# Optimization experiments

Hardware: AMD Instinct MI355X
Metric: run time of the kernel (lower is better)

Reference implementation:

```python
"""Hybrid bidirectional encoder layer (parallel gated branches), applied to two request groups with shared weights.

Inputs:
  x_prompt (BATCH, SEQ, D_MODEL), x_sample (DEC_BATCH, DEC_SEQ, D_MODEL)
  norm_pre, norm_post (DEPTH, D_MODEL)            RMSNorm gains (sandwich norm)
  w_in (DEPTH, D_MODEL, IN_WIDTH)                 single combined input projection
  w_pool_group (DEPTH, 4, POOL_GROUP, POOL_GROUP) per-group linear maps of the pooling mixer
  pool_scale (DEPTH, POOL_WIDTH)                  per-channel scale of the pooling mixer
  w_pool_proj (DEPTH, POOL_WIDTH, D_MODEL)        pooling branch -> D_MODEL
  attn_sink (DEPTH, N_HEADS)                      per-head sink logits
  w_attn_proj (DEPTH, ATTN_WIDTH, D_MODEL)        attention branch -> D_MODEL
  w_out (DEPTH, D_MODEL, D_MODEL)                 output projection after the gated merge
Outputs: (y_prompt (BATCH, SEQ, D_MODEL), y_sample (DEC_BATCH, DEC_SEQ, D_MODEL))
"""
import jax, jax.numpy as jnp
from jax import lax
import numpy as np

D_MODEL = 1024
BATCH = 16
SEQ = 2048
DEPTH = 1
DEC_BATCH = 4
DEC_SEQ = 8192

N_HEADS = 16
N_KV_HEADS = 4
HEAD_DIM = 64
ATTN_WIDTH = N_HEADS * HEAD_DIM
KV_WIDTH = N_KV_HEADS * HEAD_DIM
WINDOW = 128
BLOCK = 128
ROPE_THETA = 10000.0
POOL_WIDTH = D_MODEL
POOL_WINDOWS = (2, 4, 8, 16)
N_POOL_GROUPS = 4
POOL_GROUP = POOL_WIDTH // N_POOL_GROUPS
N_BRANCHES = 2
RMS_EPS = 1e-6
NEG_INF = -1e30
IN_WIDTH = 2 * POOL_WIDTH + 2 * ATTN_WIDTH + 2 * KV_WIDTH + N_BRANCHES * D_MODEL


def rmsnorm(x, g):
    xf = x.astype(jnp.float32)
    y = xf * lax.rsqrt(jnp.mean(xf * xf, axis=-1, keepdims=True) + RMS_EPS) * g.astype(jnp.float32)
    return y.astype(x.dtype)


def rope(x, pos):
    half = HEAD_DIM // 2
    inv = ROPE_THETA ** (-jnp.arange(half, dtype=jnp.float32) / half)
    ang = pos.astype(jnp.float32)[:, None] * inv[None, :]
    cos = jnp.cos(ang)[None, :, None, :]
    sin = jnp.sin(ang)[None, :, None, :]
    xf = x.astype(jnp.float32)
    x1, x2 = xf[..., :half], xf[..., half:]
    out = jnp.concatenate([x1 * cos - x2 * sin, x2 * cos + x1 * sin], axis=-1)
    return out.astype(x.dtype)


def multiscale_pool(u):
    B, S, _ = u.shape
    uf = u.astype(jnp.float32).reshape(B, S, N_POOL_GROUPS, POOL_GROUP)
    c = jnp.concatenate([jnp.zeros((B, 1, N_POOL_GROUPS, POOL_GROUP), jnp.float32),
                         jnp.cumsum(uf, axis=1)], axis=1)
    t = jnp.arange(S)
    outs = []
    for g, w in enumerate(POOL_WINDOWS):
        lo = jnp.clip(t - w // 2, 0, S)
        hi = jnp.clip(t - w // 2 + w, 0, S)
        cg = c[:, :, g]
        mean = (cg[:, hi] - cg[:, lo]) / (hi - lo).astype(jnp.float32)[None, :, None]
        outs.append(mean)
    return jnp.stack(outs, axis=2) - uf


def windowed_attention(q, k, v, sink):
    B, S = q.shape[0], q.shape[1]
    nb = S // BLOCK
    G = N_HEADS // N_KV_HEADS
    span = BLOCK + 2 * WINDOW
    qg = jnp.moveaxis(q.reshape(B, nb, BLOCK, N_KV_HEADS, G, HEAD_DIM), 1, 0)
    pad = ((0, 0), (WINDOW, WINDOW), (0, 0), (0, 0))
    kp = jnp.pad(k, pad)
    vp = jnp.pad(v, pad)
    rel = jnp.arange(BLOCK)[:, None] - (jnp.arange(span)[None, :] - WINDOW)
    band = jnp.abs(rel) <= WINDOW
    scale = HEAD_DIM ** -0.5
    sink_b = sink.astype(jnp.float32).reshape(1, N_KV_HEADS, G, 1, 1)

    def one_block(args):
        qb, i = args
        start = i * BLOCK
        kb = lax.dynamic_slice_in_dim(kp, start, span, axis=1)
        vb = lax.dynamic_slice_in_dim(vp, start, span, axis=1)
        kpos = start - WINDOW + jnp.arange(span)
        valid = band & ((kpos >= 0) & (kpos < S))[None, :]
        s = jnp.einsum('bqhgd,bkhd->bhgqk', qb, kb).astype(jnp.float32) * scale
        s = jnp.where(valid, s, NEG_INF)
        logits = jnp.concatenate([s, jnp.broadcast_to(sink_b, s.shape[:-1] + (1,))], axis=-1)
        p = jax.nn.softmax(logits, axis=-1)[..., :span]
        return jnp.einsum('bhgqk,bkhd->bqhgd', p.astype(vb.dtype), vb)

    o = lax.map(one_block, (qg, jnp.arange(nb)))
    return jnp.moveaxis(o, 0, 1).reshape(B, S, ATTN_WIDTH)


def encoder_layer(x, norm_pre, w_in, w_pool_group, pool_scale, w_pool_proj,
                  attn_sink, w_attn_proj, w_out, norm_post):
    B, S, _ = x.shape
    h = rmsnorm(x, norm_pre)
    z = h @ w_in
    cuts = np.cumsum([POOL_WIDTH, POOL_WIDTH, ATTN_WIDTH, KV_WIDTH, KV_WIDTH, ATTN_WIDTH]).tolist()
    pool_u, pool_g, q, k, v, attn_g, merge = jnp.split(z, cuts, axis=-1)

    pooled = multiscale_pool(pool_u).astype(x.dtype)
    pb = jnp.einsum('bsgc,gcd->bsgd', pooled, w_pool_group).reshape(B, S, POOL_WIDTH)
    pb = pb * pool_scale * jax.nn.silu(pool_g)

    pos = jnp.arange(S)
    q = rope(q.reshape(B, S, N_HEADS, HEAD_DIM), pos)
    k = rope(k.reshape(B, S, N_KV_HEADS, HEAD_DIM), pos)
    v = v.reshape(B, S, N_KV_HEADS, HEAD_DIM)
    ab = windowed_attention(q, k, v, attn_sink) * jax.nn.silu(attn_g)

    gates = jax.nn.sigmoid(merge.astype(jnp.float32)).astype(x.dtype)
    gate_pool, gate_attn = gates[..., :D_MODEL], gates[..., D_MODEL:]
    m = gate_pool * (pb @ w_pool_proj) + gate_attn * (ab @ w_attn_proj)
    out = m @ w_out
    return x + rmsnorm(out, norm_post)


def setup_inputs(seed: int = 0) -> dict:
    key = jax.random.key(seed)
    ks = jax.random.split(key, 12)
    f32 = jnp.float32
    nrm = lambda k, shape, s: jax.random.normal(k, shape, f32) * s
    return {
        "x_prompt": nrm(ks[0], (BATCH, SEQ, D_MODEL), 1.0),
        "x_sample": nrm(ks[1], (DEC_BATCH, DEC_SEQ, D_MODEL), 1.0),
        "norm_pre": 1.0 + nrm(ks[2], (DEPTH, D_MODEL), 0.05),
        "w_in": nrm(ks[3], (DEPTH, D_MODEL, IN_WIDTH), D_MODEL ** -0.5),
        "w_pool_group": nrm(ks[4], (DEPTH, N_POOL_GROUPS, POOL_GROUP, POOL_GROUP), POOL_GROUP ** -0.5),
        "pool_scale": 1.0 + nrm(ks[5], (DEPTH, POOL_WIDTH), 0.1),
        "w_pool_proj": nrm(ks[6], (DEPTH, POOL_WIDTH, D_MODEL), POOL_WIDTH ** -0.5),
        "attn_sink": nrm(ks[7], (DEPTH, N_HEADS), 1.0),
        "w_attn_proj": nrm(ks[8], (DEPTH, ATTN_WIDTH, D_MODEL), ATTN_WIDTH ** -0.5),
        "w_out": nrm(ks[9], (DEPTH, D_MODEL, D_MODEL), D_MODEL ** -0.5),
        "norm_post": 1.0 + nrm(ks[10], (DEPTH, D_MODEL), 0.05),
    }


def reference(x_prompt, x_sample, norm_pre, w_in, w_pool_group, pool_scale, w_pool_proj,
              attn_sink, w_attn_proj, w_out, norm_post):
    y_prompt = x_prompt
    y_sample = x_sample
    for l in range(DEPTH):
        y_prompt = encoder_layer(y_prompt, norm_pre[l], w_in[l], w_pool_group[l], pool_scale[l],
                                 w_pool_proj[l], attn_sink[l], w_attn_proj[l], w_out[l], norm_post[l])
        y_sample = encoder_layer(y_sample, norm_pre[l], w_in[l], w_pool_group[l], pool_scale[l],
                                 w_pool_proj[l], attn_sink[l], w_attn_proj[l], w_out[l], norm_post[l])
    return (y_prompt, y_sample)
```

## Files before the change

kernel.hip:

```cpp
#include <hip/hip_runtime.h>
#include <cstdio>
#include <cstdint>

#define LAS __attribute__((address_space(3)))
#define GAS __attribute__((address_space(1)))
typedef unsigned short bf16_t;
typedef short bf16x8 __attribute__((ext_vector_type(8)));
typedef short s16x4 __attribute__((ext_vector_type(4)));
typedef float f32x4 __attribute__((ext_vector_type(4)));
typedef float f32x16 __attribute__((ext_vector_type(16)));
typedef unsigned u32x4 __attribute__((ext_vector_type(4)));
typedef unsigned u32x2 __attribute__((ext_vector_type(2)));
typedef float f32x2_t __attribute__((ext_vector_type(2)));
typedef __bf16 bf16x2_t __attribute__((ext_vector_type(2)));

constexpr int DM = 1024, INW = 6656, NTOK = 65536, CHT = 32768  , NCHUNK = 2;
constexpr float RMS_EPS = 1e-6f;
constexpr float LOG2E = 1.4426950408889634f;
constexpr float QSCALE = 0.125f * LOG2E;

__device__ __forceinline__ unsigned cvtpk(float lo, float hi) { f32x2_t v = {lo, hi}; bf16x2_t b = __builtin_convertvector(v, bf16x2_t); return __builtin_bit_cast(unsigned, b); }
__device__ __forceinline__ float bf_lo(unsigned u) { return __uint_as_float(u << 16); }
__device__ __forceinline__ float bf_hi(unsigned u) { return __uint_as_float(u & 0xffff0000u); }
__device__ __forceinline__ float fexp(float x) { return __builtin_amdgcn_exp2f(x * LOG2E); }
// ... 72 lines not shown
        PG8_WAIT_V(6); PG8_BAR;
    }
    for (;;) {
        const bool has_next = S.next(ui + 1, nxt);
        const char* nA = has_next ? (const char*)g.A + (size_t)nxt.pm * tstepA + (size_t)nxt.pn * pnstepA : cA; const char* nB = has_next ? (const char*)g.Bt + (size_t)nxt.pn * tstepB : cB;
        for (int t = 0; t < nt; t += 2) {
            if constexpr (Epi::HAS_MID) { if (t == (nt >> 1)) E.mid(acc, cur, wr, wc, fr, fq); }
            const bool last = (t == nt - 2);
            const char* a1 = cA + (size_t)(t + 1) * kstep;
            const char* a2 = last ? nA : cA + (size_t)(t + 2) * kstep; const char* b2 = last ? nB : cB + (size_t)(t + 2) * kstep;
            const char* a3 = a2 + kstep; const char* b3 = b2 + kstep;
            if constexpr (SP2) {
            PG8_LDB(B0, 0, 0); PG8_LDB(B1, 0, 1); PG8_SCHED; PG8_LDA(At, 0, 0); PG8_STAGE(PG8_SA(1, 1), a1 + hstepA, voffA);
            PG8_WAIT_V(8); PG8_WAIT_L(0); PG8_BAR; PG8_MMA(0, 0, At, B0); PG8_MMA(0, 1, At, B1); PG8_BAR; PG8_SCHED;
            PG8_LDA(At, 0, 1); PG8_STAGE(PG8_SB(0, 0), b2, voffB); PG8_STAGE(PG8_SB(0, 1), b2 + hstepB, voffB); PG8_STAGE(PG8_SA(0, 0), a2, voffA);
            PG8_WAIT_V(8); PG8_WAIT_L(0); PG8_BAR; PG8_MMA(1, 0, At, B0); PG8_MMA(1, 1, At, B1); PG8_BAR; PG8_SCHED;
            PG8_LDB(B0, 1, 0); PG8_LDB(B1, 1, 1); PG8_SCHED; PG8_LDA(At, 1, 0); PG8_STAGE(PG8_SA(0, 1), a2 + hstepA, voffA);
            PG8_WAIT_V(8); PG8_WAIT_L(0); PG8_BAR; PG8_MMA(0, 0, At, B0); PG8_MMA(0, 1, At, B1); PG8_BAR; PG8_SCHED;
            PG8_LDA(At, 1, 1); PG8_STAGE(PG8_SB(1, 0), b3, voffB); PG8_STAGE(PG8_SB(1, 1), b3 + hstepB, voffB); PG8_STAGE(PG8_SA(1, 0), a3, voffA);
            PG8_WAIT_V(8); PG8_WAIT_L(0); PG8_BAR; PG8_MMA(1, 0, At, B0); PG8_MMA(1, 1, At, B1); PG8_BAR; PG8_SCHED;
            } else {
            PG8_LDB(B0, 0, 0); PG8_SCHED; PG8_LDA(At, 0, 0); PG8_STAGE(PG8_SA(1, 1), a1 + hstepA, voffA);
            PG8_WAIT_L(8); PG8_BAR; PG8_WAIT_L(0); PG8_MMA(0, 0, At, B0); PG8_BAR; PG8_SCHED;
            PG8_LDB(B1, 0, 1); PG8_STAGE(PG8_SB(0, 0), b2, voffB);
            PG8_BAR; PG8_WAIT_L(0); PG8_MMA(0, 1, At, B1); PG8_BAR;
            PG8_LDA(At, 0, 1); PG8_STAGE(PG8_SA(0, 0), a2, voffA);
            PG8_BAR; PG8_WAIT_L(0); PG8_MMA(1, 0, At, B0); PG8_BAR; PG8_SCHED;
            PG8_STAGE(PG8_SB(0, 1), b2 + hstepB, voffB);
            PG8_WAIT_V(6); PG8_BAR; PG8_MMA(1, 1, At, B1); PG8_BAR;
            PG8_LDB(B0, 1, 0); PG8_SCHED; PG8_LDA(At, 1, 0); PG8_STAGE(PG8_SA(0, 1), a2 + hstepA, voffA);
            PG8_WAIT_L(8); PG8_BAR; PG8_WAIT_L(0); PG8_MMA(0, 0, At, B0); PG8_BAR; PG8_SCHED;
            PG8_LDB(B1, 1, 1); PG8_STAGE(PG8_SB(1, 0), b3, voffB);
            PG8_BAR; PG8_WAIT_L(0); PG8_MMA(0, 1, At, B1); PG8_BAR;
            PG8_LDA(At, 1, 1); PG8_STAGE(PG8_SA(1, 0), a3, voffA);
            PG8_BAR; PG8_WAIT_L(0); PG8_MMA(1, 0, At, B0); PG8_BAR; PG8_SCHED;
            PG8_STAGE(PG8_SB(1, 1), b3 + hstepB, voffB);
            PG8_WAIT_V(6); PG8_BAR; PG8_MMA(1, 1, At, B1); PG8_BAR;
            }
        }
        if constexpr (ALIGN_EPI) { if (wr == 0) PG8_BAR; }
        if constexpr (!Epi::AFTER_DRAIN) { E(acc, cur, wr, wc, fr, fq); }
        if (!has_next) break;
#pragma unroll
        for (int a = 0; a < 2; ++a)
#pragma unroll
            for (int b = 0; b < 2; ++b)
#pragma unroll
                for (int m = 0; m < 4; ++m)
#pragma unroll
                    for (int n = 0; n < 2; ++n) acc[a][b][m][n] = (f32x4){0.f, 0.f, 0.f, 0.f};
        cur = nxt; cA = nA; cB = nB; ++ui;
        if constexpr (ALIGN_EPI) { if (wr == 1) PG8_BAR; }
    }
    PG8_WAIT_V(0);
    if constexpr (!ALIGN_EPI) { if (wr == 0) PG8_BAR; }
    PG8_BAR;
    if constexpr (Epi::AFTER_DRAIN) { E.fused(acc, cur, wr, wc, fr, fq, lds, wid, lane); }
#undef PG8_SA
#undef PG8_SB
#undef PG8_STAGE
#undef PG8_LDA
#undef PG8_LDB
#undef PG8_MMA
#undef PG8_WAIT_V
#undef PG8_WAIT_L
#undef PG8_BAR
#undef PG8_SCHED
}

struct EpiZ {
    static constexpr bool PERM = true, AFTER_DRAIN = false, HAS_MID = false;
    bf16_t *U, *A2, *Q, *KT, *VT, *RHO, *GA; const float *rstd, *pscale, *ropec, *ropes; int S, pad;
    __device__ __forceinline__ void operator()(const f32x4 (&acc)[2][2][4][2], const Unit& u, int wr, int wc, int fr, int fq) const {
        { int t_ = threadIdx.x; asm volatile("" : "+v"(t_)); fr = t_ & 15; fq = (t_ >> 4) & 3; }
        const int pn = u.pn, rowb = u.pm * BM + wr * 64 + fr, cl = wc * 32 + 8 * fq;
        float rs[2][4];
#pragma unroll
        for (int ai = 0; ai < 2; ++ai)
#pragma unroll
            for (int m = 0; m < 4; ++m) rs[ai][m] = rstd[rowb + ai * HALF + m * 16];
        if (pn < 4 || pn == 13) {
#pragma unroll
            for (int ai = 0; ai < 2; ++ai)
#pragma unroll
                for (int m = 0; m < 4; ++m) { const int r = rowb + ai * HALF + m * 16; const float s = rs[ai][m];
#pragma unroll
                    for (int bj = 0; bj < 2; ++bj) { const f32x4 v0 = acc[ai][bj][m][0] * s, v1 = acc[ai][bj][m][1] * s;
                        u32x4 w; w.x = cvtpk(v0[0], v0[1]); w.y = cvtpk(v0[2], v0[3]); w.z = cvtpk(v1[0], v1[1]); w.w = cvtpk(v1[2], v1[3]);
                        bf16_t* dst;
                        if (pn < 4) dst = U + (size_t)r * DM + pn * BM + bj * HALF + cl;
                        else { const int hk = bj * 2 + (wc >> 1), dh = wc & 1; dst = VT + ((size_t)(((r >> 6) * 4 + hk) * 2 + dh) * 64 + (r & 63)) * 32 + fq * 8; }
                        *(u32x4*)dst = w; } }
        } else if (pn < 8 || (pn >= 14 && pn < 18)) {
            const bool pg = pn < 8; const int cb = pg ? (pn - 4) * BM : (pn - 14) * BM;
            f32x4 ps[2][2];
#pragma unroll
            for (int bj = 0; bj < 2; ++bj)
#pragma unroll
                for (int n = 0; n < 2; ++n) ps[bj][n] = pg ? *(const f32x4*)(pscale + cb + bj * HALF + cl + 4 * n) : (f32x4){1.f, 1.f, 1.f, 1.f};
#pragma unroll
            for (int ai = 0; ai < 2; ++ai)
#pragma unroll
                for (int m = 0; m < 4; ++m) { const int r = rowb + ai * HALF + m * 16; const float s = rs[ai][m];
#pragma unroll
                    for (int bj = 0; bj < 2; ++bj) { f32x4 v0 = acc[ai][bj][m][0] * s, v1 = acc[ai][bj][m][1] * s;
#pragma unroll
                        for (int e = 0; e < 4; ++e) { v0[e] = silu_f(v0[e]) * ps[bj][0][e]; v1[e] = silu_f(v1[e]) * ps[bj][1][e]; }
                        u32x4 w; w.x = cvtpk(v0[0], v0[1]); w.y = cvtpk(v0[2], v0[3]); w.z = cvtpk(v1[0], v1[1]); w.w = cvtpk(v1[2], v1[3]);
                        *(u32x4*)(A2 + (size_t)r * 2048 + (pg ? 0 : 1024) + cb + bj * HALF + cl) = w; } }
        } else if (pn < 13) {
            const bool isq = pn < 12; const int i0 = 16 * (wc & 1) + 4 * fq; const float sc = isq ? QSCALE : 1.f;
#pragma unroll
            for (int ai = 0; ai < 2; ++ai)
#pragma unroll
                for (int m = 0; m < 4; ++m) { const int r = rowb + ai * HALF + m * 16; const float s = rs[ai][m] * sc; const int pos = r & (S - 1);
                    const f32x4 cs = *(const f32x4*)(ropec + pos * 32 + i0), sn = *(const f32x4*)(ropes + pos * 32 + i0);
#pragma unroll
                    for (int bj = 0; bj < 2; ++bj) { const f32x4 x1 = acc[ai][bj][m][0] * s, x2 = acc[ai][bj][m][1] * s;
                        const f32x4 o1 = x1 * cs - x2 * sn, o2 = x2 * cs + x1 * sn;
                        u32x4 w; w.x = cvtpk(o1[0], o1[1]); w.y = cvtpk(o1[2], o1[3]); w.z = cvtpk(o2[0], o2[1]); w.w = cvtpk(o2[2], o2[3]);
                        bf16_t* dst;
                        if (isq) dst = Q + (size_t)r * DM + (pn - 8) * BM + bj * HALF + cl;
                        else { const int hk = bj * 2 + (wc >> 1), ch = 4 * (wc & 1) + fq; dst = KT + ((size_t)(((r >> 6) * 4 + hk) * 8 + ch) * 64 + (r & 63)) * 8; }
                        *(u32x4*)dst = w; } }
        } else {
            const int cb = (pn - 18) * HALF;
#pragma unroll
            for (int ai = 0; ai < 2; ++ai)
#pragma unroll
                for (int m = 0; m < 4; ++m) { const int r = rowb + ai * HALF + m * 16; const float s = rs[ai][m];
#pragma unroll
                    for (int bj = 0; bj < 2; ++bj) { const f32x4 a = acc[ai][bj][m][0] * s, b = acc[ai][bj][m][1] * s; float ga[4], rho[4];
#pragma unroll
                        for (int e = 0; e < 4; ++e) { const float ea = fexp(-fminf(fmaxf(a[e], -30.f), 30.f)), eb = fexp(-fminf(fmaxf(b[e], -30.f), 30.f));
                            ga[e] = __builtin_amdgcn_rcpf(1.f + eb); rho[e] = (1.f + eb) * __builtin_amdgcn_rcpf(1.f + ea); }
                        const size_t off = (size_t)r * DM + cb + bj * 64 + wc * 16 + fq * 4;
                        u32x2 wr_, wg_; wr_.x = cvtpk(rho[0], rho[1]); wr_.y = cvtpk(rho[2], rho[3]); wg_.x = cvtpk(ga[0], ga[1]); wg_.y = cvtpk(ga[2], ga[3]);
                        *(u32x2*)(RHO + off) = wr_; *(u32x2*)(GA + off) = wg_; } }
        }
    }
};
struct EpiPB {
    static constexpr bool PERM = true, AFTER_DRAIN = false, HAS_MID = false;
    bf16_t* A2;
    __device__ __forceinline__ void operator()(const f32x4 (&acc)[2][2][4][2], const Unit& u, int wr, int wc, int fr, int fq) const {
        { int t_ = threadIdx.x; asm volatile("" : "+v"(t_)); fr = t_ & 15; fq = (t_ >> 4) & 3; }
        const int rowb = u.pm * BM + wr * 64 + fr, col0 = u.pn * BM + wc * 32 + 8 * fq;
#pragma unroll
        for (int ai = 0; ai < 2; ++ai)
#pragma unroll
            for (int m = 0; m < 4; ++m) { bf16_t* rowp = A2 + (size_t)(rowb + ai * HALF + m * 16) * 2048 + col0;
#pragma unroll
                for (int bj = 0; bj < 2; ++bj) { const u32x4 g = *(const u32x4*)(rowp + bj * HALF); const f32x4 v0 = acc[ai][bj][m][0], v1 = acc[ai][bj][m][1];
                    u32x4 w; w.x = cvtpk(v0[0] * bf_lo(g.x), v0[1] * bf_hi(g.x)); w.y = cvtpk(v0[2] * bf_lo(g.y), v0[3] * bf_hi(g.y));
                    w.z = cvtpk(v1[0] * bf_lo(g.z), v1[1] * bf_hi(g.z)); w.w = cvtpk(v1[2] * bf_lo(g.w), v1[3] * bf_hi(g.w));
                    *(u32x4*)(rowp + bj * HALF) = w; }
                if (m & 1) asm volatile("" ::: "memory"); }
    }
};
struct EpiM {
    static constexpr bool PERM = true, AFTER_DRAIN = false, HAS_MID = true;
    const bf16_t *RHO, *GA; bf16_t* Mo;
    __device__ __forceinline__ void mid(f32x4 (&acc)[2][2][4][2], const Unit& u, int wr, int wc, int fr, int fq) const {
        { int t_ = threadIdx.x; asm volatile("" : "+v"(t_)); fr = t_ & 15; fq = (t_ >> 4) & 3; }
        const int rowb = u.pm * BM + wr * 64 + fr, col0 = u.pn * BM + wc * 32 + 8 * fq;
#pragma unroll
        for (int ai = 0; ai < 2; ++ai)
#pragma unroll
            for (int m = 0; m < 4; ++m) { const bf16_t* rowp = RHO + (size_t)(rowb + ai * HALF + m * 16) * DM + col0;
#pragma unroll
                for (int bj = 0; bj < 2; ++bj) { const u32x4 g = *(const u32x4*)(rowp + bj * HALF);
                    acc[ai][bj][m][0] *= (f32x4){bf_lo(g.x), bf_hi(g.x), bf_lo(g.y), bf_hi(g.y)}; acc[ai][bj][m][1] *= (f32x4){bf_lo(g.z), bf_hi(g.z), bf_lo(g.w), bf_hi(g.w)}; }
                if (m & 1) asm volatile("" ::: "memory"); }
    }
    __device__ __forceinline__ void operator()(const f32x4 (&acc)[2][2][4][2], const Unit& u, int wr, int wc, int fr, int fq) const {
        { int t_ = threadIdx.x; asm volatile("" : "+v"(t_)); fr = t_ & 15; fq = (t_ >> 4) & 3; }
        const int rowb = u.pm * BM + wr * 64 + fr, col0 = u.pn * BM + wc * 32 + 8 * fq;
#pragma unroll
        for (int ai = 0; ai < 2; ++ai)
#pragma unroll
            for (int m = 0; m < 4; ++m) { const size_t ro = (size_t)(rowb + ai * HALF + m * 16) * DM + col0;
#pragma unroll
                for (int bj = 0; bj < 2; ++bj) { const u32x4 g = *(const u32x4*)(GA + ro + bj * HALF); const f32x4 v0 = acc[ai][bj][m][0], v1 = acc[ai][bj][m][1];
                    u32x4 w; w.x = cvtpk(v0[0] * bf_lo(g.x), v0[1] * bf_hi(g.x)); w.y = cvtpk(v0[2] * bf_lo(g.y), v0[3] * bf_hi(g.y));
                    w.z = cvtpk(v1[0] * bf_lo(g.z), v1[1] * bf_hi(g.z)); w.w = cvtpk(v1[2] * bf_lo(g.w), v1[3] * bf_hi(g.w));
                    *(u32x4*)(Mo + ro + bj * HALF) = w; }
                if (m & 1) asm volatile("" ::: "memory"); }
    }
};
struct EpiF32 {
    static constexpr bool PERM = false, AFTER_DRAIN = false, HAS_MID = false;
    float* C; int ldc, pad;
    __device__ __forceinline__ void operator()(const f32x4 (&acc)[2][2][4][2], const Unit& u, int wr, int wc, int fr, int fq) const {
        { int t_ = threadIdx.x; asm volatile("" : "+v"(t_)); fr = t_ & 15; fq = (t_ >> 4) & 3; }
        const int row0 = u.pm * BM + wr * 64 + fr, col0 = u.pn * BM + wc * 32 + 4 * fq;
#pragma unroll
        for (int ai = 0; ai < 2; ++ai)
#pragma unroll
            for (int m = 0; m < 4; ++m) { float* rowp = C + (size_t)(row0 + ai * HALF + m * 16) * ldc + col0;
#pragma unroll
                for (int bj = 0; bj < 2; ++bj)
#pragma unroll
                    for (int n = 0; n < 2; ++n) *(f32x4*)(rowp + bj * HALF + n * 16) = acc[ai][bj][m][n]; }
    }
};
}

namespace att {
constexpr int SLOT = 8192, LDS_K = 0, LDS_V = 5 * SLOT, LDS_WS = 10 * SLOT, LDS_OST = LDS_WS + 8 * 256, LDS_END = LDS_OST + 8 * 4096;
__device__ __forceinline__ int crow(int r, int hi) { return (r & 3) + 8 * (r >> 2) + 4 * hi; }
__device__ __forceinline__ s16x4 vtr(const LAS unsigned char* p) { typedef short v4i16_t __attribute__((ext_vector_type(4))); return __builtin_bit_cast(s16x4, __builtin_amdgcn_ds_read_tr16_b64_v4i16((LAS v4i16_t*)p)); }

template <int THRL>
__device__ __forceinline__ void attn_unit(LAS unsigned char* shm, int row0  , int S, int hk, int qb,
                                          const bf16_t* Q, const bf16_t* KT, const bf16_t* VT, bf16_t* A2, const float* sink) {
    int tid_ = threadIdx.x; asm volatile("" : "+v"(tid_));
    const int tid = tid_, lane = tid & 63, r32 = lane & 31, hi = lane >> 5, wid = __builtin_amdgcn_readfirstlane(tid >> 6);
    const int hq = hk * 4 + (wid & 3), qh = 2 * qb + (wid >> 2), ntile = S >> 6, T0 = row0 >> 6;
#pragma unroll
    for (int s = 0; s < 5; ++s) { const int tile = qb - 2 + s;
        if (tile >= 0 && tile < ntile) {
            const u32x4 kv = *(const u32x4*)((const char*)KT + ((size_t)((T0 + tile) * 4 + hk) << 13) + tid * 16);
            const u32x4 vv = *(const u32x4*)((const char*)VT + ((size_t)((T0 + tile) * 4 + hk) << 13) + tid * 16);
            *(LAS u32x4*)(shm + LDS_K + s * SLOT + tid * 16) = kv; *(LAS u32x4*)(shm + LDS_V + s * SLOT + tid * 16) = vv; } }
    const size_t qrow = (size_t)(row0 + qh * 32 + r32);
    bf16x8 qr[4];
#pragma unroll
    for (int s = 0; s < 4; ++s) qr[s] = *(const bf16x8*)(Q + qrow * DM + hq * 64 + s * 16 + hi * 8);
    LAS float* wsf = (LAS float*)(shm + LDS_WS) + wid * 64;
    float mhat = sink[hq] * LOG2E, l_reg = (hi == 0) ? 1.f : 0.f;
    f32x16 o[2]; o[0] = f32x16{}; o[1] = f32x16{};
    __syncthreads();
    const LAS unsigned char* vb0 = shm + LDS_V + ((lane >> 4) & 1) * 32 + (lane & 3) * 8 + (4 * hi + ((lane & 15) >> 2)) * 64;
    for (int i = 0; i < 9; ++i) {
        const int ht = qh - 4 + i;
        if (ht < 0 || ht >= 2 * ntile) continue;
        const int slot = (ht >> 1) - (qb - 2), half = ht & 1;
        const LAS unsigned char* kp = shm + LDS_K + slot * SLOT + half * 512 + hi * 1024 + r32 * 16;
        f32x16 p;
#pragma unroll
        for (int r = 0; r < 16; ++r) p[r] = -mhat;
#pragma unroll
        for (int s = 0; s < 4; ++s) { const bf16x8 kf = *(const LAS bf16x8*)(kp + s * 2048); p = __builtin_amdgcn_mfma_f32_32x32x16_bf16(kf, qr[s], p, 0, 0, 0); }
        if (i == 0) {
#pragma unroll
            for (int r = 0; r < 16; ++r) if (crow(r, hi) < r32) p[r] = -INFINITY;
        }
        if (i == 8) {
#pragma unroll
            for (int r = 0; r < 16; ++r) if (crow(r, hi) > r32) p[r] = -INFINITY;
        }
        float rm = fmaxf(fmaxf(p[0], p[1]), fmaxf(p[2], p[3]));
#pragma unroll
        for (int r = 4; r < 16; r += 4) rm = fmaxf(rm, fmaxf(fmaxf(p[r], p[r + 1]), fmaxf(p[r + 2], p[r + 3])));
        { auto rr = __builtin_amdgcn_permlane32_swap(__float_as_uint(rm), __float_as_uint(rm), false, false); rm = fmaxf(__uint_as_float(rr[0]), __uint_as_float(rr[1])); }
        if (__any(rm > (float)THRL)) {
            const float dl = fmaxf(rm, 0.f); mhat += dl;
#pragma unroll
            for (int r = 0; r < 16; ++r) p[r] -= dl;
            const float f = __builtin_amdgcn_exp2f(-dl); l_reg *= f;
            if (hi == 0) wsf[r32] = f;
            asm volatile("s_waitcnt lgkmcnt(0)" ::: "memory");
#pragma unroll
            for (int r = 0; r < 16; ++r) { const float fr_ = wsf[crow(r, hi)]; o[0][r] *= fr_; o[1][r] *= fr_; }
            asm volatile("s_waitcnt lgkmcnt(0)" ::: "memory");
        }
        float sacc = 0.f;
#pragma unroll
        for (int r = 0; r < 16; ++r) { p[r] = __builtin_amdgcn_exp2f(p[r]); sacc += p[r]; }
        l_reg += sacc;
        u32x4 pw0, pw1;
        pw0.x = cvtpk(p[0], p[1]); pw0.y = cvtpk(p[2], p[3]); pw0.z = cvtpk(p[4], p[5]); pw0.w = cvtpk(p[6], p[7]);
        pw1.x = cvtpk(p[8], p[9]); pw1.y = cvtpk(p[10], p[11]); pw1.z = cvtpk(p[12], p[13]); pw1.w = cvtpk(p[14], p[15]);
        const bf16x8 pa0 = __builtin_bit_cast(bf16x8, pw0), pa1 = __builtin_bit_cast(bf16x8, pw1);
        const LAS unsigned char* vb = vb0 + slot * SLOT + half * 2048;
#pragma unroll
        for (int dh = 0; dh < 2; ++dh) {
            const s16x4 l0 = vtr(vb + dh * 4096), h0 = vtr(vb + dh * 4096 + 512), l1 = vtr(vb + dh * 4096 + 1024), h1 = vtr(vb + dh * 4096 + 1536);
            const bf16x8 v0 = (bf16x8){l0[0], l0[1], l0[2], l0[3], h0[0], h0[1], h0[2], h0[3]}, v1 = (bf16x8){l1[0], l1[1], l1[2], l1[3], h1[0], h1[1], h1[2], h1[3]};
            o[dh] = __builtin_amdgcn_mfma_f32_32x32x16_bf16(pa0, v0, o[dh], 0, 0, 0);
            o[dh] = __builtin_amdgcn_mfma_f32_32x32x16_bf16(pa1, v1, o[dh], 0, 0, 0);
        }
    }
    { auto rr = __builtin_amdgcn_permlane32_swap(__float_as_uint(l_reg), __float_as_uint(l_reg), false, false); l_reg = __uint_as_float(rr[0]) + __uint_as_float(rr[1]); }
    if (hi == 0) wsf[32 + r32] = l_reg;
    asm volatile("s_waitcnt lgkmcnt(0)" ::: "memory");
    LAS bf16_t* stg = (LAS bf16_t*)(shm + LDS_OST) + wid * 2048;
#pragma unroll
    for (int r = 0; r < 16; ++r) { const int orow = crow(r, hi); const float rl = __builtin_amdgcn_rcpf(wsf[32 + orow]);
        stg[orow * 64 + r32] = (bf16_t)(cvtpk(o[0][r] * rl, 0.f) & 0xffffu); stg[orow * 64 + 32 + r32] = (bf16_t)(cvtpk(o[1][r] * rl, 0.f) & 0xffffu); }
    asm volatile("s_waitcnt lgkmcnt(0)" ::: "memory");
    bf16_t* orow0 = A2 + (size_t)(row0 + qh * 32) * 2048 + 1024 + hq * 64;
#pragma unroll
    for (int i = 0; i < 4; ++i) { const int row = i * 8 + (lane >> 3), ch = lane & 7; const u32x4 v = *(const LAS u32x4*)(stg + row * 64 + ch * 8);
        bf16_t* gp = orow0 + (size_t)row * 2048 + ch * 8; const u32x4 g = *(const u32x4*)gp;
        u32x4 w; w.x = cvtpk(bf_lo(v.x) * bf_lo(g.x), bf_hi(v.x) * bf_hi(g.x)); w.y = cvtpk(bf_lo(v.y) * bf_lo(g.y), bf_hi(v.y) * bf_hi(g.y));
        w.z = cvtpk(bf_lo(v.z) * bf_lo(g.z), bf_hi(v.z) * bf_hi(g.z)); w.w = cvtpk(bf_lo(v.w) * bf_lo(g.w), bf_hi(v.w) * bf_hi(g.w));
        *(u32x4*)gp = w; }
    __syncthreads();
}
}

constexpr int NWAVES = 8;
#ifndef MK_MULTI
#define MK_MULTI 0
#endif
constexpr size_t MiB = 1u << 20;
constexpr size_t WS_CTL = 0, CTL_ZERO_BYTES = 1 * MiB;
constexpr size_t WS_WIN = 1 * MiB, WS_WPG = 14 * MiB, WS_W2 = 15 * MiB, WS_WOUT = 19 * MiB, WS_ROPE = 21 * MiB, WS_RSTD = 23 * MiB;
constexpr size_t WS_A2 = 32 * MiB, WS_U = 160 * MiB, WS_Q = 224 * MiB, WS_KT = 288 * MiB, WS_VT = 304 * MiB, WS_RHO = 320 * MiB, WS_GA = 384 * MiB, WS_END = 448 * MiB;
constexpr size_t WS_M = WS_U;
constexpr int CW_BAR = 4096;
constexpr int RING_BYTES = 131072, LDSCTL_OFF = RING_BYTES, MISC_OFF = LDSCTL_OFF + 320, LDS_BYTES = 147456;
static_assert(att::LDS_END <= RING_BYTES, "attention scratch fits the ring");

typedef GAS unsigned gu32;
#define XB_TMO      128
#define XB_XCNT(j)  (256  + 64 * (j))
#define XB_XSUB(j)  (1280 + 64 * (j))
#define XB_XGEN(j)  (2304 + 64 * (j))
#define XB_TOP      3328
#define XB_TOPGEN   3392
#define XCD_BAR_WORDS 3456
#define XB_SPIN_CAP (1u << 18)
__device__ __forceinline__ unsigned xb_ld(unsigned* p)              { return __hip_atomic_load(p, __ATOMIC_RELAXED, __HIP_MEMORY_SCOPE_AGENT); }
__device__ __forceinline__ unsigned xb_add(unsigned* p, unsigned v) { return __hip_atomic_fetch_add(p, v, __ATOMIC_RELAXED, __HIP_MEMORY_SCOPE_AGENT); }
__device__ __forceinline__ unsigned xb_xcc_id() { return (unsigned)__builtin_amdgcn_s_getreg((3 << 11) | 20) & 0xFu; }
#define XB_SPIN(cond, bar) do { unsigned _sp = 0; while (cond) { __builtin_amdgcn_s_sleep(1); \
    if ((++_sp & 255u) == 0u) { if (xb_ld(&(bar)[XB_TMO])) break; if (_sp > XB_SPIN_CAP) { atomicAdd(&(bar)[XB_TMO], 1u); break; } } } } while (0)
struct XcdBarrier { unsigned* bar; unsigned x; volatile LAS unsigned* st; };
__device__ __forceinline__ XcdBarrier xcd_barrier_post(unsigned* bar, volatile LAS unsigned* st) {
    XcdBarrier b; b.bar = bar; b.x = xb_xcc_id(); b.st = st;
    if (threadIdx.x == 0) (void)xb_add(&bar[XB_XCNT(b.x)], 1u);
    return b;
}
__device__ __forceinline__ void xcd_barrier_complete(unsigned* bar, unsigned x, unsigned& nloc, unsigned& nx) {
    const unsigned G = gridDim.x * gridDim.y * gridDim.z;
    unsigned sum, cnt, mine, sp = 0u;
    for (;;) {
        sum = 0u; cnt = 0u; mine = 0u;
#pragma unroll
        for (unsigned j = 0; j < 16; ++j) { const unsigned c = xb_ld(&bar[XB_XCNT(j)]); sum += c; cnt += (c > 0u) ? 1u : 0u; mine = (j == x) ? c : mine; }
        if (sum == G) break;
        __builtin_amdgcn_s_sleep(1);
        if ((++sp & 255u) == 0u) { if (xb_ld(&bar[XB_TMO])) break; if (sp > XB_SPIN_CAP) { atomicAdd(&bar[XB_TMO], 1u); break; } }
    }
    nloc = mine > 0u ? mine : 1u; nx = cnt > 0u ? cnt : 1u;
}
__device__ __forceinline__ void xcd_barrier(const XcdBarrier& b) {
    asm volatile("s_waitcnt vmcnt(0)" ::: "memory");
    __syncthreads();
    if (threadIdx.x == 0) {
        unsigned* bar = b.bar;
        __builtin_amdgcn_s_waitcnt(0);
        unsigned nloc = b.st[0], nx = b.st[1];
        if (nloc == 0u) { xcd_barrier_complete(bar, b.x, nloc, nx); b.st[0] = nloc; b.st[1] = nx; }
        const unsigned old = xb_add(&bar[XB_XSUB(b.x)], 1u);
        const unsigned gen = old / nloc;
        if (old + 1u == (gen + 1u) * nloc) {
            __builtin_amdgcn_fence(__ATOMIC_RELEASE, "agent");
            asm volatile("s_waitcnt vmcnt(0)" ::: "memory");
            const unsigned og = xb_add(&bar[XB_TOP], 1u);
            const unsigned tg = og / nx;
            if (og + 1u == (tg + 1u) * nx) xb_add(&bar[XB_TOPGEN], 1u);
            else XB_SPIN(xb_ld(&bar[XB_TOPGEN]) == tg, bar);
            __builtin_amdgcn_fence(__ATOMIC_ACQUIRE, "agent");
            xb_add(&bar[XB_XGEN(b.x)], 1u);
            asm volatile("s_waitcnt vmcnt(0)" ::: "memory");
        } else {
            XB_SPIN(xb_ld(&bar[XB_XGEN(b.x)]) == gen, bar);
            __builtin_amdgcn_fence(__ATOMIC_ACQUIRE, "agent");
            asm volatile("s_waitcnt vmcnt(0)" ::: "memory");
        }
    }
    __syncthreads();
}

__device__ __forceinline__ float wave_sum(float v) {
#define WS_SWZ(o) v += __uint_as_float((unsigned)__builtin_amdgcn_ds_swizzle((int)__float_as_uint(v), 0x1f | ((o) << 10)))
    WS_SWZ(1); WS_SWZ(2); WS_SWZ(4); WS_SWZ(8); WS_SWZ(16);
#undef WS_SWZ
    auto rr = __builtin_amdgcn_permlane32_swap(__float_as_uint(v), __float_as_uint(v), false, false);
    return __uint_as_float(rr[0]) + __uint_as_float(rr[1]);
}
__device__ __forceinline__ int win_src_col(int n) {
    if (n < 2048) return n;
    if (n < 3328) { const int j = n & 63, base = n - j, i8 = j >> 3, w = j & 7; return base + ((w < 4) ? (4 * i8 + w) : (32 + 4 * i8 + (w - 4))); }
    if (n < 4608) return n;
    const int j = n - 4608, blk = j >> 3, w = j & 7; return 4608 + ((w < 4) ? (4 * blk + w) : (1024 + 4 * blk + (w - 4)));
}
template <bool WIN>
__device__ __forceinline__ void p0_transpose_item(const float* W, int N, const float* gk, bf16_t* WT, int ldt, int row_off, int col_off, LAS float* scr, int item, int lane) {
    const int nblk = N / 32, kb = item / nblk, nb = item % nblk, k0 = 64 * kb, n0 = 32 * nb;
    const int sc = WIN ? win_src_col(n0 + (lane & 31)) : (n0 + (lane & 31));
#pragma unroll 8
    for (int i = 0; i < 32; ++i) { const int kk = 2 * i + (lane >> 5); float v = W[(size_t)(k0 + kk) * N + sc]; if (WIN) v *= gk[k0 + kk]; scr[kk * 33 + (lane & 31)] = v; }
    asm volatile("s_waitcnt lgkmcnt(0)" ::: "memory");
    const int c = lane & 7;
#pragma unroll
    for (int j = 0; j < 4; ++j) { const int n = (lane >> 3) + 8 * j; const LAS float* s = scr + (8 * c) * 33 + n;
        u32x4 o; o.x = cvtpk(s[0 * 33], s[1 * 33]); o.y = cvtpk(s[2 * 33], s[3 * 33]); o.z = cvtpk(s[4 * 33], s[5 * 33]); o.w = cvtpk(s[6 * 33], s[7 * 33]);
        *(u32x4*)(WT + (size_t)(row_off + n0 + n) * ldt + col_off + k0 + 8 * c) = o; }
    asm volatile("s_waitcnt lgkmcnt(0)" ::: "memory");
}

struct Args { const float* in[11]; float* out; unsigned char* ws; int st_lo, st_hi; };

__global__ void __launch_bounds__(NWAVES * 64, 2) mk_fwd(Args args) {
    extern __shared__ __attribute__((aligned(16))) unsigned char lds_raw[];
    LAS unsigned char* lds = (LAS unsigned char*)lds_raw;
    volatile LAS unsigned* MISC = (volatile LAS unsigned*)(lds + MISC_OFF);
    const int tid = threadIdx.x, lane = tid & 63, wave = __builtin_amdgcn_readfirstlane(tid >> 6);
    const int G = gridDim.x, bx = blockIdx.x;
    const int vcu = (G % 8 == 0) ? (bx % 8) * (G / 8) + bx / 8 : bx;
    unsigned char* ws = args.ws;
    const float* x_prompt = args.in[0]; const float* x_sample = args.in[1]; const float* norm_pre = args.in[2]; const float* w_in = args.in[3]; const float* w_pg = args.in[4];
    const float* pool_scale = args.in[5]; const float* w_pp = args.in[6]; const float* sink = args.in[7]; const float* w_ap = args.in[8]; const float* w_out = args.in[9]; const float* norm_post = args.in[10];
    bf16_t* WIN_T = (bf16_t*)(ws + WS_WIN); bf16_t* WPG_T = (bf16_t*)(ws + WS_WPG); bf16_t* W2_T = (bf16_t*)(ws + WS_W2); bf16_t* WOUT_T = (bf16_t*)(ws + WS_WOUT);
    float* ROPEC = (float*)(ws + WS_ROPE); float* ROPES = ROPEC + 8192 * 32; float* RSTD = (float*)(ws + WS_RSTD);
    bf16_t* A2 = (bf16_t*)(ws + WS_A2); bf16_t* U = (bf16_t*)(ws + WS_U); bf16_t* Qb = (bf16_t*)(ws + WS_Q); bf16_t* KT = (bf16_t*)(ws + WS_KT); bf16_t* VT = (bf16_t*)(ws + WS_VT);
    bf16_t* RHO = (bf16_t*)(ws + WS_RHO); bf16_t* GA = (bf16_t*)(ws + WS_GA); bf16_t* Mb = (bf16_t*)(ws + WS_M);

    for (int u = tid; u < (LDS_BYTES - LDSCTL_OFF) / 4; u += NWAVES * 64) ((LAS unsigned*)(lds + LDSCTL_OFF))[u] = 0u;
    __syncthreads();
    XcdBarrier bar; bar.bar = (unsigned*)(ws + WS_CTL) + CW_BAR; bar.x = 0; bar.st = nullptr;
    if (!MK_MULTI) bar = xcd_barrier_post((unsigned*)(ws + WS_CTL) + CW_BAR, MISC + 8);

    const int gw = vcu * NWAVES + wave, NGW = G * NWAVES;
    const int lo = args.st_lo, hi_ = args.st_hi;
#define IN(k) (lo <= (k) && (k) < hi_)
#define SEAM(k) do { if (IN(k) && IN((k) + 1)) xcd_barrier(bar); } while (0)
    {
        if (IN(0)) {
            LAS float* scr = (LAS float*)(lds + wave * 16384);
            constexpr int I_WIN = (DM / 64) * (INW / 32), I_PG = (256 / 64) * (256 / 32), I_SQ = (DM / 64) * (DM / 32);
            constexpr int NITEMS = I_WIN + 4 * I_PG + 3 * I_SQ;
            for (int it = gw; it < NITEMS; it += NGW) {
                int r = it;
                if (r < I_WIN) { p0_transpose_item<true>(w_in, INW, norm_pre, WIN_T, DM, 0, 0, scr, r, lane); continue; } r -= I_WIN;
                if (r < 4 * I_PG) { const int g = r / I_PG; p0_transpose_item<false>(w_pg + (size_t)g * 65536, 256, nullptr, WPG_T, 256, g * 256, 0, scr, r % I_PG, lane); continue; } r -= 4 * I_PG;
                if (r < I_SQ) { p0_transpose_item<false>(w_pp, DM, nullptr, W2_T, 2048, 0, 0, scr, r, lane); continue; } r -= I_SQ;
                if (r < I_SQ) { p0_transpose_item<false>(w_ap, DM, nullptr, W2_T, 2048, 0, 1024, scr, r, lane); continue; } r -= I_SQ;
                p0_transpose_item<false>(w_out, DM, nullptr, WOUT_T, DM, 0, 0, scr, r, lane);
            }
            for (int m = gw; m < NTOK; m += NGW) {
                const float* xrow = (m < CHT ? x_prompt + (size_t)m * DM : x_sample + (size_t)(m - CHT) * DM);
                bf16_t* orow = (bf16_t*)(args.out + (size_t)(m / CHT) * CHT * DM) + (size_t)(m % CHT) * DM;
                const f32x4* xr = (const f32x4*)xrow + lane;
                f32x4 v[4]; float s = 0.f;
#pragma unroll
                for (int j = 0; j < 4; ++j) { v[j] = xr[64 * j]; s += (v[j].x * v[j].x + v[j].y * v[j].y) + (v[j].z * v[j].z + v[j].w * v[j].w); }
                s = wave_sum(s);
                if (lane == 0) RSTD[m] = 1.0f / sqrtf(s * (1.f / DM) + RMS_EPS);
                u32x2* o8 = (u32x2*)orow + lane;
#pragma unroll
                for (int j = 0; j < 4; ++j) { u32x2 w; w.x = cvtpk(v[j].x, v[j].y); w.y = cvtpk(v[j].z, v[j].w); o8[64 * j] = w; }
            }
            for (int e = gw * 64 + lane; e < 8192 * 32; e += NGW * 64) {
                const int i = e & 31, pos = e >> 5;
                const float inv = (float)pow(10000.0, -(double)i / 32.0);
                const float ang = (float)pos * inv;
                ROPEC[e] = (float)cos((double)ang); ROPES[e] = (float)sin((double)ang);
            }
        }
        SEAM(0);
    }
#pragma unroll 1
    for (int c = 0; c < NCHUNK; ++c) {
        const int sb_ = 1 + 6 * c;
        const int S = c == 0 ? 2048 : 8192;
        const float* xc = c == 0 ? x_prompt : x_sample;
        float* yc = args.out + (size_t)c * CHT * DM;
        bf16_t* XB = (bf16_t*)yc;
        bf16_t* POOLED = (bf16_t*)yc + (size_t)CHT * DM;
        const float* rstd_c = RSTD + (size_t)c * CHT;
        if (IN(sb_ + 0)) {
            pg8::Gemm g{XB, WIN_T, DM, DM, DM, 0}; pg8::StaticOrder So; So.init(CHT, INW, G, bx);
            pg8::EpiZ E{U, A2, Qb, KT, VT, RHO, GA, rstd_c, pool_scale, ROPEC, ROPES, S, 0};
            pg8::gemm_phase<pg8::EpiZ, pg8::StaticOrder, true, true>(lds, g, So, E);
        }
        SEAM(sb_ + 0);
        if (IN(sb_ + 1)) {
            int ln = lane; asm volatile("" : "+v"(ln));
            for (int it = gw; it < (CHT / 2) * 4; it += NGW) {
                const int g = it & 3, tok = 2 * (it >> 2) + (ln >> 5), cc = g * 256 + (ln & 31) * 8;
                const int pos = tok & (S - 1), sb = tok - pos, w = 2 << g;
                int wl = pos - (w >> 1), wh = wl + w; wl = wl < 0 ? 0 : wl; wh = wh > S ? S : wh;
                float sm[8];
#pragma unroll
                for (int e = 0; e < 8; ++e) sm[e] = 0.f;
                for (int j = wl; j < wh; ++j) { const u32x4 v = *(const u32x4*)(U + (size_t)(sb + j) * DM + cc);
                    sm[0] += bf_lo(v.x); sm[1] += bf_hi(v.x); sm[2] += bf_lo(v.y); sm[3] += bf_hi(v.y); sm[4] += bf_lo(v.z); sm[5] += bf_hi(v.z); sm[6] += bf_lo(v.w); sm[7] += bf_hi(v.w); }
                const float ic = 1.f / (float)(wh - wl);
                const u32x4 sv = *(const u32x4*)(U + (size_t)tok * DM + cc);
                u32x4 o; o.x = cvtpk(sm[0] * ic - bf_lo(sv.x), sm[1] * ic - bf_hi(sv.x)); o.y = cvtpk(sm[2] * ic - bf_lo(sv.y), sm[3] * ic - bf_hi(sv.y));
                o.z = cvtpk(sm[4] * ic - bf_lo(sv.z), sm[5] * ic - bf_hi(sv.z)); o.w = cvtpk(sm[6] * ic - bf_lo(sv.w), sm[7] * ic - bf_hi(sv.w));
                *(u32x4*)(POOLED + (size_t)tok * DM + cc) = o;
            }
            const int nqb = S >> 6, nunits = (CHT / S) * 4 * nqb, per = (nunits + G - 1) / G;
            for (int k = 0; k < per; ++k) { const int ui = vcu * per + k; if (ui >= nunits) break;
                const int qb = ui % nqb, hk = (ui / nqb) & 3, sq = ui / (nqb * 4);
                att::attn_unit<4>(lds, sq * S, S, hk, qb, Qb, KT, VT, A2, sink); }
        }
        SEAM(sb_ + 1);
        if (IN(sb_ + 2)) {
            pg8::Gemm g{POOLED, WPG_T, DM, 256, 256, 256}; pg8::StaticOrder So; So.init(CHT, DM, G, bx);
            pg8::EpiPB E{A2};
            pg8::gemm_phase<pg8::EpiPB, pg8::StaticOrder, true, true>(lds, g, So, E);
        }
        SEAM(sb_ + 2);
        if (IN(sb_ + 3)) {
            pg8::Gemm g{A2, W2_T, 2048, 2048, 2048, 0}; pg8::StaticOrder So; So.init(CHT, DM, G, bx);
            pg8::EpiM E{RHO, GA, Mb};
            pg8::gemm_phase<pg8::EpiM, pg8::StaticOrder, true, true>(lds, g, So, E);
        }
        SEAM(sb_ + 3);
        if (IN(sb_ + 4)) {
            pg8::Gemm g{Mb, WOUT_T, DM, DM, DM, 0}; pg8::StaticOrder So; So.init(CHT, DM, G, bx);
            pg8::EpiF32 E{yc, DM, 0};
            pg8::gemm_phase<pg8::EpiF32, pg8::StaticOrder, true, true>(lds, g, So, E);
        }
        SEAM(sb_ + 4);
        if (IN(sb_ + 5)) {
            int ln = lane; asm volatile("" : "+v"(ln));
            for (int m = gw; m < CHT; m += NGW) {
                f32x4* orow = (f32x4*)(yc + (size_t)m * DM) + ln; const f32x4* xr = (const f32x4*)(xc + (size_t)m * DM) + ln;
                f32x4 v[4]; float s = 0.f;
#pragma unroll
                for (int j = 0; j < 4; ++j) { v[j] = orow[64 * j]; s += (v[j].x * v[j].x + v[j].y * v[j].y) + (v[j].z * v[j].z + v[j].w * v[j].w); }
                const float r = 1.0f / sqrtf(wave_sum(s) * (1.f / DM) + RMS_EPS);
#pragma unroll
                for (int j = 0; j < 4; ++j) { const f32x4 gg = ((const f32x4*)norm_post)[ln + 64 * j]; orow[64 * j] = xr[64 * j] + v[j] * r * gg; }
            }
        }
        SEAM(sb_ + 5);
    }
#undef IN
#undef SEAM
}

extern "C" void kernel_launch(void* const* d_in, const int* in_sizes, int n_in, void* d_out, int out_size, void* d_ws, size_t ws_size, hipStream_t stream) {
    static int grid = 0;
    if (grid == 0) {
        if (n_in != 11 || out_size != NTOK * DM || ws_size < WS_END) { fprintf(stderr, "kernel_launch: unexpected shapes / workspace (%d inputs, out %d, ws %zu)\n", n_in, out_size, ws_size); grid = -1; return; }
        int dev = 0, cus = 0, per_cu = 0;
        if (hipGetDevice(&dev) != hipSuccess || hipDeviceGetAttribute(&cus, hipDeviceAttributeMultiprocessorCount, dev) != hipSuccess) { grid = -1; return; }
        if (hipFuncSetAttribute((const void*)mk_fwd, hipFuncAttributeMaxDynamicSharedMemorySize, LDS_BYTES) != hipSuccess) { fprintf(stderr, "kernel_launch: hipFuncSetAttribute failed\n"); grid = -1; return; }
        if (hipOccupancyMaxActiveBlocksPerMultiprocessor(&per_cu, (const void*)mk_fwd, NWAVES * 64, LDS_BYTES) != hipSuccess || per_cu < 1) { fprintf(stderr, "kernel_launch: occupancy query says %d blocks per CU\n", per_cu); grid = -1; (void)hipGetLastError(); return; }
        grid = cus;
    }
    if (grid < 0) return;
    (void)hipMemsetAsync((char*)d_ws + WS_CTL, 0, CTL_ZERO_BYTES, stream);
    Args a{};
    for (int i = 0; i < 11; ++i) a.in[i] = (const float*)d_in[i];
    a.out = (float*)d_out; a.ws = (unsigned char*)d_ws;
    constexpr int NSTEPS = 1 + NCHUNK * 6;
#if MK_MULTI
    for (int s = 0; s < NSTEPS; ++s) { a.st_lo = s; a.st_hi = s + 1; hipLaunchKernelGGL(mk_fwd, dim3(grid), dim3(NWAVES * 64), LDS_BYTES, stream, a); }
#else
    a.st_lo = 0; a.st_hi = NSTEPS;
    hipLaunchKernelGGL(mk_fwd, dim3(grid), dim3(NWAVES * 64), LDS_BYTES, stream, a);
#endif
}
```

Baseline: 2.272 ms.

## Fold pooling group maps into input projection weights and drop the pooled GEMM stage

```diff
diff --git a/kernel.hip b/kernel.hip
--- a/kernel.hip
+++ b/kernel.hip
@@ -398,6 +398,9 @@
 }
 
 constexpr int NWAVES = 8;
+#ifndef DUP_MASK
+#define DUP_MASK 0
+#endif
 #ifndef MK_MULTI
 #define MK_MULTI 0
 #endif
@@ -500,6 +503,57 @@
     asm volatile("s_waitcnt lgkmcnt(0)" ::: "memory");
 }
 
+
+__device__ __forceinline__ void p0_fold_item(const float* W, const float* Wg, const float* gk, bf16_t* WT, LAS float* scr, int item, int lane) {
+    const int db = item & 7, kb = (item >> 3) & 15, g = item >> 7, k0 = 64 * kb, d0 = 32 * db;
+    LAS float* sA = scr; LAS float* sB = scr + 64 * 33;
+    float acc[32];
+#pragma unroll
+    for (int d = 0; d < 32; ++d) acc[d] = 0.f;
+    for (int cc = 0; cc < 8; ++cc) {
+#pragma unroll 8
+        for (int i = 0; i < 32; ++i) { const int kk = 2 * i + (lane >> 5); sA[kk * 33 + (lane & 31)] = W[(size_t)(k0 + kk) * INW + g * 256 + cc * 32 + (lane & 31)]; }
+#pragma unroll 8
+        for (int i = 0; i < 16; ++i) { const int ci = 2 * i + (lane >> 5); sB[ci * 32 + (lane & 31)] = Wg[(size_t)g * 65536 + (size_t)(cc * 32 + ci) * 256 + d0 + (lane & 31)]; }
+        asm volatile("s_waitcnt vmcnt(0) lgkmcnt(0)" ::: "memory");
+#pragma unroll 4
+        for (int ci = 0; ci < 32; ++ci) { const float a = sA[lane * 33 + ci];
+#pragma unroll
+            for (int d4 = 0; d4 < 8; ++d4) { const f32x4 b = *(const LAS f32x4*)(sB + ci * 32 + 4 * d4); acc[4 * d4] = fmaf(a, b.x, acc[4 * d4]); acc[4 * d4 + 1] = fmaf(a, b.y, acc[4 * d4 + 1]); acc[4 * d4 + 2] = fmaf(a, b.z, acc[4 * d4 + 2]); acc[4 * d4 + 3] = fmaf(a, b.w, acc[4 * d4 + 3]); } }
+        asm volatile("s_waitcnt lgkmcnt(0)" ::: "memory");
+    }
+    const float gg = gk[k0 + lane];
+#pragma unroll
+    for (int d = 0; d < 32; ++d) sA[lane * 33 + d] = acc[d] * gg;
+    asm volatile("s_waitcnt lgkmcnt(0)" ::: "memory");
+    const int c = lane & 7;
+#pragma unroll
+    for (int j = 0; j < 4; ++j) { const int n = (lane >> 3) + 8 * j; const LAS float* sp = sA + (8 * c) * 33 + n;
+        u32x4 o; o.x = cvtpk(sp[0 * 33], sp[1 * 33]); o.y = cvtpk(sp[2 * 33], sp[3 * 33]); o.z = cvtpk(sp[4 * 33], sp[5 * 33]); o.w = cvtpk(sp[6 * 33], sp[7 * 33]);
+        *(u32x4*)(WT + (size_t)(g * 256 + d0 + n) * DM + k0 + 8 * c) = o; }
+    asm volatile("s_waitcnt lgkmcnt(0)" ::: "memory");
+}
+template <int W>
+__device__ __forceinline__ void pool_item(const bf16_t* U, bf16_t* A2, int tok, int cc, int S) {
+    const int pos = tok & (S - 1), sb = tok - pos;
+    u32x4 v[W];
+#pragma unroll
+    for (int i = 0; i < W; ++i) { int j = pos - W / 2 + i; j = j < 0 ? 0 : (j > S - 1 ? S - 1 : j); v[i] = *(const u32x4*)(U + (size_t)(sb + j) * DM + cc); }
+    bf16_t* gp = A2 + (size_t)tok * 2048 + cc; const u32x4 g = *(const u32x4*)gp;
+    float sm[8];
+#pragma unroll
+    for (int e = 0; e < 8; ++e) sm[e] = 0.f;
+#pragma unroll
+    for (int i = 0; i < W; ++i) { const int j = pos - W / 2 + i; const float ok = (j >= 0 && j < S) ? 1.f : 0.f;
+        sm[0] = fmaf(ok, bf_lo(v[i].x), sm[0]); sm[1] = fmaf(ok, bf_hi(v[i].x), sm[1]); sm[2] = fmaf(ok, bf_lo(v[i].y), sm[2]); sm[3] = fmaf(ok, bf_hi(v[i].y), sm[3]);
+        sm[4] = fmaf(ok, bf_lo(v[i].z), sm[4]); sm[5] = fmaf(ok, bf_hi(v[i].z), sm[5]); sm[6] = fmaf(ok, bf_lo(v[i].w), sm[6]); sm[7] = fmaf(ok, bf_hi(v[i].w), sm[7]); }
+    int wl = pos - W / 2, wh = wl + W; wl = wl < 0 ? 0 : wl; wh = wh > S ? S : wh;
+    const float ic = 1.f / (float)(wh - wl); const u32x4 sv = v[W / 2];
+    u32x4 o; o.x = cvtpk((sm[0] * ic - bf_lo(sv.x)) * bf_lo(g.x), (sm[1] * ic - bf_hi(sv.x)) * bf_hi(g.x)); o.y = cvtpk((sm[2] * ic - bf_lo(sv.y)) * bf_lo(g.y), (sm[3] * ic - bf_hi(sv.y)) * bf_hi(g.y));
+    o.z = cvtpk((sm[4] * ic - bf_lo(sv.z)) * bf_lo(g.z), (sm[5] * ic - bf_hi(sv.z)) * bf_hi(g.z)); o.w = cvtpk((sm[6] * ic - bf_lo(sv.w)) * bf_lo(g.w), (sm[7] * ic - bf_hi(sv.w)) * bf_hi(g.w));
+    *(u32x4*)gp = o;
+}
+
 struct Args { const float* in[11]; float* out; unsigned char* ws; int st_lo, st_hi; };
 
 __global__ void __launch_bounds__(NWAVES * 64, 2) mk_fwd(Args args) {
@@ -527,14 +581,14 @@
 #define IN(k) (lo <= (k) && (k) < hi_)
 #define SEAM(k) do { if (IN(k) && IN((k) + 1)) xcd_barrier(bar); } while (0)
     {
-        if (IN(0)) {
+        if (IN(0)) for (int rep_ = 0; rep_ < ((DUP_MASK & 1) ? 2 : 1); ++rep_) {
             LAS float* scr = (LAS float*)(lds + wave * 16384);
-            constexpr int I_WIN = (DM / 64) * (INW / 32), I_PG = (256 / 64) * (256 / 32), I_SQ = (DM / 64) * (DM / 32);
-            constexpr int NITEMS = I_WIN + 4 * I_PG + 3 * I_SQ;
+            constexpr int I_FOLD = 4 * 16 * 8, I_WIN = (DM / 64) * (INW / 32), I_SQ = (DM / 64) * (DM / 32);
+            constexpr int NITEMS = I_FOLD + I_WIN + 3 * I_SQ;
             for (int it = gw; it < NITEMS; it += NGW) {
                 int r = it;
-                if (r < I_WIN) { p0_transpose_item<true>(w_in, INW, norm_pre, WIN_T, DM, 0, 0, scr, r, lane); continue; } r -= I_WIN;
-                if (r < 4 * I_PG) { const int g = r / I_PG; p0_transpose_item<false>(w_pg + (size_t)g * 65536, 256, nullptr, WPG_T, 256, g * 256, 0, scr, r % I_PG, lane); continue; } r -= 4 * I_PG;
+                if (r < I_FOLD) { p0_fold_item(w_in, w_pg, norm_pre, WIN_T, scr, r, lane); continue; } r -= I_FOLD;
+                if (r < I_WIN) { if ((r % (INW / 32)) >= 32) p0_transpose_item<true>(w_in, INW, norm_pre, WIN_T, DM, 0, 0, scr, r, lane); continue; } r -= I_WIN;
                 if (r < I_SQ) { p0_transpose_item<false>(w_pp, DM, nullptr, W2_T, 2048, 0, 0, scr, r, lane); continue; } r -= I_SQ;
                 if (r < I_SQ) { p0_transpose_item<false>(w_ap, DM, nullptr, W2_T, 2048, 0, 1024, scr, r, lane); continue; } r -= I_SQ;
                 p0_transpose_item<false>(w_out, DM, nullptr, WOUT_T, DM, 0, 0, scr, r, lane);
@@ -563,14 +617,13 @@
     }
 #pragma unroll 1
     for (int c = 0; c < NCHUNK; ++c) {
-        const int sb_ = 1 + 6 * c;
+        const int sb_ = 1 + 5 * c;
         const int S = c == 0 ? 2048 : 8192;
         const float* xc = c == 0 ? x_prompt : x_sample;
         float* yc = args.out + (size_t)c * CHT * DM;
         bf16_t* XB = (bf16_t*)yc;
-        bf16_t* POOLED = (bf16_t*)yc + (size_t)CHT * DM;
         const float* rstd_c = RSTD + (size_t)c * CHT;
-        if (IN(sb_ + 0)) {
+        if (IN(sb_ + 0)) for (int rep_ = 0; rep_ < ((DUP_MASK & 2) ? 2 : 1); ++rep_) {
             pg8::Gemm g{XB, WIN_T, DM, DM, DM, 0}; pg8::StaticOrder So; So.init(CHT, INW, G, bx);
             pg8::EpiZ E{U, A2, Qb, KT, VT, RHO, GA, rstd_c, pool_scale, ROPEC, ROPES, S, 0};
             pg8::gemm_phase<pg8::EpiZ, pg8::StaticOrder, true, true>(lds, g, So, E);
@@ -578,20 +631,10 @@
         SEAM(sb_ + 0);
         if (IN(sb_ + 1)) {
             int ln = lane; asm volatile("" : "+v"(ln));
+            for (int rep_ = 0; rep_ < 1; ++rep_)
             for (int it = gw; it < (CHT / 2) * 4; it += NGW) {
                 const int g = it & 3, tok = 2 * (it >> 2) + (ln >> 5), cc = g * 256 + (ln & 31) * 8;
-                const int pos = tok & (S - 1), sb = tok - pos, w = 2 << g;
-                int wl = pos - (w >> 1), wh = wl + w; wl = wl < 0 ? 0 : wl; wh = wh > S ? S : wh;
-                float sm[8];
-#pragma unroll
-                for (int e = 0; e < 8; ++e) sm[e] = 0.f;
-                for (int j = wl; j < wh; ++j) { const u32x4 v = *(const u32x4*)(U + (size_t)(sb + j) * DM + cc);
-                    sm[0] += bf_lo(v.x); sm[1] += bf_hi(v.x); sm[2] += bf_lo(v.y); sm[3] += bf_hi(v.y); sm[4] += bf_lo(v.z); sm[5] += bf_hi(v.z); sm[6] += bf_lo(v.w); sm[7] += bf_hi(v.w); }
-                const float ic = 1.f / (float)(wh - wl);
-                const u32x4 sv = *(const u32x4*)(U + (size_t)tok * DM + cc);
-                u32x4 o; o.x = cvtpk(sm[0] * ic - bf_lo(sv.x), sm[1] * ic - bf_hi(sv.x)); o.y = cvtpk(sm[2] * ic - bf_lo(sv.y), sm[3] * ic - bf_hi(sv.y));
-                o.z = cvtpk(sm[4] * ic - bf_lo(sv.z), sm[5] * ic - bf_hi(sv.z)); o.w = cvtpk(sm[6] * ic - bf_lo(sv.w), sm[7] * ic - bf_hi(sv.w));
-                *(u32x4*)(POOLED + (size_t)tok * DM + cc) = o;
+                if (g == 0) pool_item<2>(U, A2, tok, cc, S); else if (g == 1) pool_item<4>(U, A2, tok, cc, S); else if (g == 2) pool_item<8>(U, A2, tok, cc, S); else pool_item<16>(U, A2, tok, cc, S);
             }
             const int nqb = S >> 6, nunits = (CHT / S) * 4 * nqb, per = (nunits + G - 1) / G;
             for (int k = 0; k < per; ++k) { const int ui = vcu * per + k; if (ui >= nunits) break;
@@ -599,25 +642,19 @@
                 att::attn_unit<4>(lds, sq * S, S, hk, qb, Qb, KT, VT, A2, sink); }
         }
         SEAM(sb_ + 1);
-        if (IN(sb_ + 2)) {
-            pg8::Gemm g{POOLED, WPG_T, DM, 256, 256, 256}; pg8::StaticOrder So; So.init(CHT, DM, G, bx);
-            pg8::EpiPB E{A2};
-            pg8::gemm_phase<pg8::EpiPB, pg8::StaticOrder, true, true>(lds, g, So, E);
-        }
-        SEAM(sb_ + 2);
-        if (IN(sb_ + 3)) {
+        if (IN(sb_ + 2)) for (int rep_ = 0; rep_ < ((DUP_MASK & 8) ? 2 : 1); ++rep_) {
             pg8::Gemm g{A2, W2_T, 2048, 2048, 2048, 0}; pg8::StaticOrder So; So.init(CHT, DM, G, bx);
             pg8::EpiM E{RHO, GA, Mb};
             pg8::gemm_phase<pg8::EpiM, pg8::StaticOrder, true, true>(lds, g, So, E);
         }
-        SEAM(sb_ + 3);
-        if (IN(sb_ + 4)) {
+        SEAM(sb_ + 2);
+        if (IN(sb_ + 3)) for (int rep_ = 0; rep_ < ((DUP_MASK & 16) ? 2 : 1); ++rep_) {
             pg8::Gemm g{Mb, WOUT_T, DM, DM, DM, 0}; pg8::StaticOrder So; So.init(CHT, DM, G, bx);
             pg8::EpiF32 E{yc, DM, 0};
             pg8::gemm_phase<pg8::EpiF32, pg8::StaticOrder, true, true>(lds, g, So, E);
         }
-        SEAM(sb_ + 4);
-        if (IN(sb_ + 5)) {
+        SEAM(sb_ + 3);
+        if (IN(sb_ + 4)) {
             int ln = lane; asm volatile("" : "+v"(ln));
             for (int m = gw; m < CHT; m += NGW) {
                 f32x4* orow = (f32x4*)(yc + (size_t)m * DM) + ln; const f32x4* xr = (const f32x4*)(xc + (size_t)m * DM) + ln;
@@ -629,7 +666,7 @@
                 for (int j = 0; j < 4; ++j) { const f32x4 gg = ((const f32x4*)norm_post)[ln + 64 * j]; orow[64 * j] = xr[64 * j] + v[j] * r * gg; }
             }
         }
-        SEAM(sb_ + 5);
+        SEAM(sb_ + 4);
     }
 #undef IN
 #undef SEAM
@@ -650,7 +687,7 @@
     Args a{};
     for (int i = 0; i < 11; ++i) a.in[i] = (const float*)d_in[i];
     a.out = (float*)d_out; a.ws = (unsigned char*)d_ws;
-    constexpr int NSTEPS = 1 + NCHUNK * 6;
+    constexpr int NSTEPS = 1 + NCHUNK * 5;
 #if MK_MULTI
     for (int s = 0; s < NSTEPS; ++s) { a.st_lo = s; a.st_hi = s + 1; hipLaunchKernelGGL(mk_fwd, dim3(grid), dim3(NWAVES * 64), LDS_BYTES, stream, a); }
 #else
```

Result: faster. 1.962 ms (-13.7%).
